# Kernel optimization log

Measured on AMD Instinct MI355X. Metric: run time of the kernel, lower is better.

Reference implementation:

```python
import math
import jax, jax.numpy as jnp
from jax import lax
import numpy as np

D_MODEL = 2048
BATCH = 4
SEQ = 4096
DEPTH = 4

GRID_W = 64
CTX_LEN = 256
EPS = 1e-6
CONV_K = 3
CHUNK = 128
N_BRANCH = 4
BRANCH_WIDTH = D_MODEL // 2
SSD_INNER = BRANCH_WIDTH
SSD_HEAD_DIM = 64
SSD_HEADS = SSD_INNER // SSD_HEAD_DIM
SSD_GROUPS = 4
SSD_STATE = 128
SSD_CONV_CH = SSD_INNER + 2 * SSD_GROUPS * SSD_STATE
POOL_WIDTH = BRANCH_WIDTH
POOL_WINDOWS = (2, 4, 8, 16)
N_POOL = len(POOL_WINDOWS)
POOL_GROUP = POOL_WIDTH // N_POOL
SC_WIDTH = BRANCH_WIDTH
RET_V = BRANCH_WIDTH
RET_HEADS = 8
RET_V_HEAD = RET_V // RET_HEADS
RET_K_HEAD = RET_V_HEAD // 2
RET_QK = RET_HEADS * RET_K_HEAD
ROPE_BASE = 10000.0
D_FF = 256 * ((8 * D_MODEL // 3 + 255) // 256)
SPLIT_SIZES = (SSD_INNER, SSD_CONV_CH, SSD_HEADS, POOL_WIDTH, SC_WIDTH, SC_WIDTH, SC_WIDTH,
               RET_QK, RET_QK, RET_V, RET_V)
IN_COLS = sum(SPLIT_SIZES)
SPLIT_OFFSETS = tuple(int(o) for o in np.cumsum(SPLIT_SIZES)[:-1])


def rmsnorm(x, w):
    xf = x.astype(jnp.float32)
    y = xf * lax.rsqrt(jnp.mean(jnp.square(xf), axis=-1, keepdims=True) + EPS)
    return (y * w).astype(x.dtype)


def head_layernorm(y):
    yf = y.astype(jnp.float32)
    mu = jnp.mean(yf, axis=-1, keepdims=True)
    var = jnp.mean(jnp.square(yf - mu), axis=-1, keepdims=True)
    return ((yf - mu) * lax.rsqrt(var + EPS)).astype(y.dtype)


def modulate(h, shift, scale):
    return h * (1.0 + scale) + shift


def dwconv_centered(u, w):
    k_taps = w.shape[0]
    pad = k_taps // 2
    n = u.shape[1]
    up = jnp.pad(u, ((0, 0), (pad, pad), (0, 0)))
    y = up[:, 0:n] * w[0]
    for j in range(1, k_taps):
        y = y + up[:, j:j + n] * w[j]
    return y


def chunked_scan(q, k, v, log_a, h0):
    bsz, n, nh, dn = q.shape
    dp = v.shape[-1]
    nc = n // CHUNK
    f32 = jnp.float32
    qc = q.astype(f32).reshape(bsz, nc, CHUNK, nh, dn)
    kc = k.astype(f32).reshape(bsz, nc, CHUNK, nh, dn)
    vc = v.astype(f32).reshape(bsz, nc, CHUNK, nh, dp)
    cum = jnp.cumsum(log_a.astype(f32).reshape(bsz, nc, CHUNK, nh), axis=2)
    causal = jnp.tril(jnp.ones((CHUNK, CHUNK), dtype=bool))[None, None, :, :, None]
    seg = cum[:, :, :, None, :] - cum[:, :, None, :, :]
    decay = jnp.exp(jnp.where(causal, seg, -jnp.inf))
    scores = jnp.einsum('bcihn,bcjhn->bcijh', qc, kc) * decay
    y_intra = jnp.einsum('bcijh,bcjhp->bcihp', scores, vc)
    last = cum[:, :, -1:, :]
    w_in = jnp.exp(last - cum)
    states = jnp.einsum('bcjhn,bcjhp->bchnp', kc * w_in[..., None], vc)
    chunk_decay = jnp.exp(last[:, :, 0, :])

    def step(h, inp):
        s, d = inp
        return h * d[:, :, None, None] + s, h

    h_final, h_enter = lax.scan(step, h0.astype(f32),
                                (jnp.moveaxis(states, 1, 0), jnp.moveaxis(chunk_decay, 1, 0)))
    h_enter = jnp.moveaxis(h_enter, 0, 1)
    y_inter = jnp.einsum('bcihn,bchnp->bcihp', qc, h_enter) * jnp.exp(cum)[..., None]
    y = (y_intra + y_inter).reshape(bsz, n, nh, dp)
    return y.astype(q.dtype), h_final


def bidir_scan(q, k, v_f, v_b, la_f, la_b, h0_f, h0_b):
    y_f, h_f = chunked_scan(q, k, v_f, la_f, h0_f)
    fl = lambda a: jnp.flip(a, axis=1)
    y_b, h_b = chunked_scan(fl(q), fl(k), fl(v_b), fl(la_b), h0_b)
    return y_f + fl(y_b), h_f, h_b


def axial_rope(t, rows):
    dh = t.shape[-1]
    half = dh // 2
    quarter = half // 2
    f32 = jnp.float32
    row = jnp.repeat(jnp.arange(rows), GRID_W).astype(f32)
    col = jnp.tile(jnp.arange(GRID_W), rows).astype(f32)
    inv = ROPE_BASE ** (-jnp.arange(quarter, dtype=f32) / quarter)

    def rot(xp, pos):
        ang = pos[:, None] * inv[None, :]
        cos = jnp.cos(ang)[None, :, None, :]
        sin = jnp.sin(ang)[None, :, None, :]
        x1 = xp[..., :quarter].astype(f32)
        x2 = xp[..., quarter:].astype(f32)
        return jnp.concatenate([x1 * cos - x2 * sin, x1 * sin + x2 * cos], axis=-1)

    return jnp.concatenate([rot(t[..., :half], row), rot(t[..., half:], col)], axis=-1).astype(t.dtype)


def multiscale_pool(u, pool_w, pool_scale):
    bsz, n, _ = u.shape
    f32 = jnp.float32
    g = u.reshape(bsz, n, N_POOL, POOL_GROUP).astype(f32)
    cs = jnp.pad(jnp.cumsum(g, axis=1), ((0, 0), (1, 0), (0, 0), (0, 0)))
    t = jnp.arange(n)
    means = []
    for gi, win in enumerate(POOL_WINDOWS):
        lo = jnp.clip(t - win // 2, 0, n)
        hi = jnp.clip(t - win // 2 + win, 0, n)
        csg = cs[:, :, gi]
        s = csg[:, hi] - csg[:, lo]
        means.append(s / (hi - lo).astype(f32)[None, :, None])
    pooled = (jnp.stack(means, axis=2) - g).astype(u.dtype)
    y = jnp.einsum('blgc,gcd->blgd', pooled, pool_w)
    return y.reshape(bsz, n, POOL_WIDTH) * pool_scale


def stream_features(h, lp, rows):
    bsz, n, _ = h.shape
    f32 = jnp.float32
    u = h @ lp['w_in']
    z, xbc, dt_raw, pool_in, sc_b, sc_c, sc_x, rq, rk, rv, rg = jnp.split(u, SPLIT_OFFSETS, axis=-1)
    xbc = jax.nn.silu(dwconv_centered(xbc, lp['ssd_conv_w']) + lp['ssd_conv_b'])
    xs, bm, cm = jnp.split(xbc, (SSD_INNER, SSD_INNER + SSD_GROUPS * SSD_STATE), axis=-1)
    xh = xs.reshape(bsz, n, SSD_HEADS, SSD_HEAD_DIM)
    rep = SSD_HEADS // SSD_GROUPS
    bm = jnp.repeat(bm.reshape(bsz, n, SSD_GROUPS, SSD_STATE), rep, axis=2)
    cm = jnp.repeat(cm.reshape(bsz, n, SSD_GROUPS, SSD_STATE), rep, axis=2)
    dt = jax.nn.softplus(dt_raw.astype(f32)[:, :, None, :] + lp['ssd_dt_bias'].astype(f32))
    a = -jnp.exp(lp['ssd_a_log'].astype(f32))
    la = dt * a
    v = xh[:, :, None] * dt[..., None]
    ssd = (cm, bm, v[:, :, 0], v[:, :, 1], la[:, :, 0], la[:, :, 1])
    q = rq.reshape(bsz, n, RET_HEADS, RET_K_HEAD) * (RET_K_HEAD ** -0.5)
    k = rk.reshape(bsz, n, RET_HEADS, RET_K_HEAD)
    if rows is not None:
        q = axial_rope(q, rows)
        k = axial_rope(k, rows)
    vr = rv.reshape(bsz, n, RET_HEADS, RET_V_HEAD)
    la_r = jnp.broadcast_to(jax.nn.log_sigmoid(lp['ret_decay_logit'].astype(f32)), (bsz, n, 2, RET_HEADS))
    ret = (q, k, vr, vr, la_r[:, :, 0], la_r[:, :, 1])
    return dict(ssd=ssd, ret=ret, xh=xh, z=z, pool_in=pool_in, sc=(sc_b, sc_c, sc_x), rg=rg)


def mixer_out(h, f, y_ssd_scan, y_ret_scan, lp):
    bsz, n, _ = h.shape
    y = (y_ssd_scan + f['xh'] * lp['ssd_d'][:, None]).reshape(bsz, n, SSD_INNER)
    y_ssd = rmsnorm(y * jax.nn.silu(f['z']), lp['ssd_norm_w'])
    y_pool = multiscale_pool(f['pool_in'], lp['pool_w'], lp['pool_scale'])
    sc_b, sc_c, sc_x = f['sc']
    y_sc = sc_b * dwconv_centered(sc_c * sc_x, lp['sconv_w'])
    y_ret = jax.nn.silu(f['rg']) * head_layernorm(y_ret_scan).reshape(bsz, n, RET_V)
    merged = None
    for i, yb in enumerate((y_ssd, y_pool, y_sc, y_ret)):
        gate = jax.nn.sigmoid(h @ lp['w_gate'][i] + lp['b_gate'][i])
        term = gate * (yb @ lp['w_branch'][i])
        merged = term if merged is None else merged + term
    return merged @ lp['w_o']


def conv_ffn(h, lp):
    u = dwconv_centered(h @ lp['ffn_up'], lp['ffn_conv_w']) + lp['ffn_conv_b']
    a, b = jnp.split(u, 2, axis=-1)
    return (jax.nn.silu(a) * b) @ lp['ffn_down']


def setup_inputs(seed: int = 0) -> dict:
    key = jax.random.key(seed)
    k = jax.random.split(key, 28)
    f32 = jnp.float32
    L, D = DEPTH, D_MODEL

    def nrm(kk, shape, scale):
        return jax.random.normal(kk, shape, f32) * scale

    def gain(kk, shape):
        return 1.0 + nrm(kk, shape, 0.02)

    dt0 = jnp.exp(jax.random.uniform(k[11], (L, 2, SSD_HEADS), f32, math.log(1e-3), math.log(1e-1)))
    gam = 1.0 - jnp.exp2(-(5.0 + jnp.arange(RET_HEADS, dtype=f32)))
    gam_logit = jnp.log(gam) - jnp.log1p(-gam)
    return {
        'x': nrm(k[0], (BATCH, SEQ, D), 1.0),
        'c': nrm(k[1], (BATCH, D), 1.0),
        'ctx': nrm(k[2], (BATCH, CTX_LEN, D), 1.0),
        'c_ctx': nrm(k[3], (D,), 1.0),
        'w_mod': nrm(k[4], (L, D, 6 * D), 0.5 * D ** -0.5),
        'b_mod': nrm(k[5], (L, 6 * D), 0.01),
        'norm1_w': gain(k[6], (L, D)),
        'w_in': nrm(k[7], (L, D, IN_COLS), D ** -0.5),
        'ssd_conv_w': nrm(k[8], (L, CONV_K, SSD_CONV_CH), CONV_K ** -0.5),
        'ssd_conv_b': nrm(k[9], (L, SSD_CONV_CH), 0.01),
        'ssd_a_log': jnp.log(jax.random.uniform(k[10], (L, 2, SSD_HEADS), f32, 1.0, 16.0)),
        'ssd_dt_bias': dt0 + jnp.log(-jnp.expm1(-dt0)),
        'ssd_d': 1.0 + nrm(k[12], (L, SSD_HEADS), 0.1),
        'ssd_norm_w': gain(k[13], (L, SSD_INNER)),
        'pool_w': nrm(k[14], (L, N_POOL, POOL_GROUP, POOL_GROUP), POOL_GROUP ** -0.5),
        'pool_scale': gain(k[15], (L, POOL_WIDTH)),
        'sconv_w': nrm(k[16], (L, CONV_K, SC_WIDTH), CONV_K ** -0.5),
        'ret_decay_logit': jnp.broadcast_to(gam_logit, (L, 2, RET_HEADS)) + nrm(k[17], (L, 2, RET_HEADS), 0.05),
        'w_branch': nrm(k[18], (L, N_BRANCH, BRANCH_WIDTH, D), BRANCH_WIDTH ** -0.5),
        'w_gate': nrm(k[19], (L, N_BRANCH, D, D), D ** -0.5),
        'b_gate': nrm(k[20], (L, N_BRANCH, D), 0.01),
        'w_o': nrm(k[21], (L, D, D), D ** -0.5),
        'norm2_w': gain(k[22], (L, D)),
        'ffn_up': nrm(k[23], (L, D, 2 * D_FF), D ** -0.5),
        'ffn_conv_w': nrm(k[24], (L, CONV_K, 2 * D_FF), CONV_K ** -0.5),
        'ffn_conv_b': nrm(k[25], (L, 2 * D_FF), 0.01),
        'ffn_down': nrm(k[26], (L, D_FF, D), D_FF ** -0.5),
        'final_norm_w': gain(k[27], (D,)),
    }


def reference(x, c, ctx, c_ctx, w_mod, b_mod, norm1_w, w_in, ssd_conv_w, ssd_conv_b, ssd_a_log,
              ssd_dt_bias, ssd_d, ssd_norm_w, pool_w, pool_scale, sconv_w, ret_decay_logit,
              w_branch, w_gate, b_gate, w_o, norm2_w, ffn_up, ffn_conv_w, ffn_conv_b, ffn_down,
              final_norm_w):
    bsz, n_lat, _ = x.shape
    rows = n_lat // GRID_W
    xl, xc = x, ctx
    ssd0 = jnp.zeros((bsz, SSD_HEADS, SSD_STATE, SSD_HEAD_DIM), jnp.float32)
    ret0 = jnp.zeros((bsz, RET_HEADS, RET_K_HEAD, RET_V_HEAD), jnp.float32)
# ... rest of the reference not shown
```

## Files before the change

### kernel.hip

```cpp
#include <hip/hip_runtime.h>
#include <cstdio>
#include <cstdint>

#ifndef MK_PER_PHASE
#define MK_PER_PHASE 0
#endif

namespace pg8 {
#define PG8_LAS __attribute__((address_space(3)))
typedef unsigned short bf16_t;
typedef short bf16x8 __attribute__((ext_vector_type(8)));
typedef float f32x4 __attribute__((ext_vector_type(4)));
typedef unsigned u32x4 __attribute__((ext_vector_type(4)));
constexpr int BM = 256, BK = 64, HALF = 128, HTB = HALF * BK * 2, STAGE_BYTES = 8 * HTB, NXCD = 8, WGM = 8;

__host__ __device__ __forceinline__ int lds_byte(int r, int c) { const int st = (r >> 4) * 2 + (c >> 5), rr = r & 15, cc = c & 31, ob = rr * 64 + cc * 2; return st * 1024 + (ob ^ (((ob >> 9) & 1) << 5)); }
__host__ __device__ __forceinline__ void stage_rc(int b, int& R, int& C) { const int st = b / 1024, sb = b % 1024, swz = sb ^ (((sb >> 9) & 1) << 5); R = (st >> 1) * 16 + swz / 64; C = (st & 1) * 32 + (swz % 64) / 2; }
__host__ __device__ __forceinline__ int perm32(int rho) { const int n = rho >> 4, i = rho & 15; return 8 * (i >> 2) + 4 * n + (i & 3); }

struct Unit { int pm, pn, sub; };
struct Gemm { const char* A; const char* B; size_t a_tile, a_pn, a_sub, b_tile, b_sub; int lda, ldb, K; };

template <int NSUB> struct TileOrder {
    int nM, nN, nwg, G, c, wgm;
    __device__ __forceinline__ void init(int nM_, int nN_, int G_, int c_, int wgm_ = 4) { nM = nM_; nN = nN_; nwg = nM * nN; G = G_; c = c_; wgm = wgm_; }
    __device__ __forceinline__ bool next(int i, Unit& u) const {
        const int sub = i % NSUB; const long L = (long)(i / NSUB) * G + c; if (L >= nwg) return false;
        int wgid = (int)L; { const int q = nwg / NXCD, r = nwg % NXCD, xcd = wgid % NXCD, off = wgid / NXCD; wgid = (xcd < r ? xcd * (q + 1) : r * (q + 1) + (xcd - r) * q) + off; }
        const int nig = wgm * nN, gid = wgid / nig, fm = gid * wgm, gsz = (nM - fm) < wgm ? (nM - fm) : wgm;
        u.pm = fm + ((wgid % nig) % gsz); u.pn = (wgid % nig) / gsz; u.sub = sub; return true;
    }
};

template <int NSUB> struct SplitOrder {
    int nM, nN, pm0, G, c;
    __device__ __forceinline__ void init(int nM_, int nN_, int pm0_, int G_, int c_) { nM = nM_; nN = nN_; pm0 = pm0_; G = G_; c = c_; }
    __device__ __forceinline__ bool next(int i, Unit& u) const {
        const int j = i * G + c; if (j >= nM * nN * NSUB) return false;
        const int tile = j / NSUB; u.sub = j % NSUB; u.pm = pm0 + tile / nN; u.pn = tile % nN; return true;
    }
};
typedef __bf16 bf16x2_t __attribute__((ext_vector_type(2)));
typedef float f32x2_t __attribute__((ext_vector_type(2)));
__device__ __forceinline__ unsigned cvt_pk_bf16(float lo, float hi) { const f32x2_t v = {lo, hi}; return __builtin_bit_cast(unsigned, __builtin_convertvector(v, bf16x2_t)); }

template <class Epi, class Sched>
__device__ __forceinline__ void gemm_phase(PG8_LAS unsigned char* lds, const Gemm g, const Sched& S, const Epi& E) {
    int tid_ = threadIdx.x; asm volatile("" : "+v"(tid_));
    const int tid = tid_, wid = __builtin_amdgcn_readfirstlane(tid >> 6), lane = tid & 63, wr = wid >> 2, wc = wid & 3, fr = lane & 15, fq = lane >> 4;
    const int K = g.K, nt = K / BK;
    unsigned voffA[2], voffB[2];
#pragma unroll
    for (int i = 0; i < 2; ++i) { int R, C; stage_rc(tid * 16 + i * 8192, R, C); const int Rb = Epi::PERM ? ((R & ~31) + perm32(R & 31)) : R;
        voffA[i] = (unsigned)(R * g.lda + C) * 2u; voffB[i] = (unsigned)(Rb * g.ldb + C) * 2u; }
    const size_t kstep = (size_t)(BK * 2);
    const size_t hstepA = (size_t)HALF * g.lda * 2, hstepB = (size_t)HALF * g.ldb * 2;
    const unsigned ldsw = (unsigned)wid * 1024u;
    const int aoff = lds_byte(wr * 64 + fr, fq * 8), boff = lds_byte(wc * 32 + fr, fq * 8);
#define PG8_SA(b, h) (((b) * 2 + (h)) * HTB)
#define PG8_SB(b, h) ((4 + (b) * 2 + (h)) * HTB)
#define PG8_STAGE(bufoff, gbase, voff) do { _Pragma("unroll") for (int _i = 0; _i < 2; ++_i) \
        __builtin_amdgcn_global_load_lds((const unsigned*)((const char*)(gbase) + (voff)[_i]), (PG8_LAS unsigned*)(lds + (bufoff) + ldsw + _i * 8192), 16, 0, 0); } while (0)
#define PG8_LDA(dst, b, h) do { _Pragma("unroll") for (int m = 0; m < 4; ++m) _Pragma("unroll") for (int k = 0; k < 2; ++k) dst[m][k] = *(const PG8_LAS bf16x8*)(lds + PG8_SA(b, h) + aoff + m * 2048 + k * 1024); } while (0)
#define PG8_LDB(dst, b, h) do { _Pragma("unroll") for (int n = 0; n < 2; ++n) _Pragma("unroll") for (int k = 0; k < 2; ++k) dst[n][k] = *(const PG8_LAS bf16x8*)(lds + PG8_SB(b, h) + boff + n * 2048 + k * 1024); } while (0)
#define PG8_MMA(ai, bj, At, Bt) do { __builtin_amdgcn_s_setprio(1); _Pragma("unroll") for (int m = 0; m < 4; ++m) _Pragma("unroll") for (int n = 0; n < 2; ++n) _Pragma("unroll") for (int k = 0; k < 2; ++k) \
        acc[ai][bj][m][n] = __builtin_amdgcn_mfma_f32_16x16x32_bf16(Bt[n][k], At[m][k], acc[ai][bj][m][n], 0, 0, 0); __builtin_amdgcn_s_setprio(0); } while (0)
#define PG8_WAIT_V(n) asm volatile("s_waitcnt vmcnt(" #n ")" ::: "memory")
#define PG8_WAIT_L(n) asm volatile("s_waitcnt lgkmcnt(" #n ")" ::: "memory")
#define PG8_BAR __builtin_amdgcn_s_barrier()
#define PG8_SCHED __builtin_amdgcn_sched_barrier(0)
    Unit cur, nxt; int ui = 0;
    if (!S.next(0, cur)) return;
    if constexpr (Epi::PRE) E.pre(lds, cur, wid, lane, 0);
    f32x4 acc[2][2][4][2];
#pragma unroll
    for (int a = 0; a < 2; ++a)
#pragma unroll
        for (int b = 0; b < 2; ++b)
#pragma unroll
            for (int m = 0; m < 4; ++m)
#pragma unroll
                for (int n = 0; n < 2; ++n) acc[a][b][m][n] = (f32x4){0.f, 0.f, 0.f, 0.f};
    bf16x8 At[4][2], B0[2][2], B1[2][2];
    const char* cA = g.A + (size_t)cur.pm * g.a_tile + (size_t)cur.pn * g.a_pn + (size_t)cur.sub * g.a_sub;
    const char* cB = g.B + (size_t)cur.pn * g.b_tile + (size_t)cur.sub * g.b_sub;
    PG8_STAGE(PG8_SB(0, 0), cB, voffB); PG8_STAGE(PG8_SB(0, 1), cB + hstepB, voffB); PG8_STAGE(PG8_SA(0, 0), cA, voffA); PG8_STAGE(PG8_SA(0, 1), cA + hstepA, voffA);
    if (wr == 1) PG8_BAR;
    PG8_WAIT_V(2); PG8_BAR;
    PG8_STAGE(PG8_SB(1, 0), cB + kstep, voffB); PG8_STAGE(PG8_SA(1, 0), cA + kstep, voffA); PG8_STAGE(PG8_SB(1, 1), cB + hstepB + kstep, voffB);
    PG8_WAIT_V(6); PG8_BAR;
    for (;;) {
        const bool has_next = S.next(ui + 1, nxt);
        const char* nA = has_next ? g.A + (size_t)nxt.pm * g.a_tile + (size_t)nxt.pn * g.a_pn + (size_t)nxt.sub * g.a_sub : cA;
        const char* nB = has_next ? g.B + (size_t)nxt.pn * g.b_tile + (size_t)nxt.sub * g.b_sub : cB;
        for (int t = 0; t < nt; t += 2) {
            const bool last = (t == nt - 2);
            const char* a1 = cA + (size_t)(t + 1) * kstep;
            const char* a2 = last ? nA : cA + (size_t)(t + 2) * kstep; const char* b2 = last ? nB : cB + (size_t)(t + 2) * kstep;
            const char* a3 = a2 + kstep; const char* b3 = b2 + kstep;
            PG8_LDB(B0, 0, 0); PG8_LDB(B1, 0, 1); PG8_SCHED; PG8_LDA(At, 0, 0); PG8_STAGE(PG8_SA(1, 1), a1 + hstepA, voffA);
            PG8_WAIT_V(8); PG8_WAIT_L(0); PG8_BAR; PG8_MMA(0, 0, At, B0); PG8_MMA(0, 1, At, B1); PG8_BAR; PG8_SCHED;
            PG8_LDA(At, 0, 1); PG8_STAGE(PG8_SB(0, 0), b2, voffB); PG8_STAGE(PG8_SB(0, 1), b2 + hstepB, voffB); PG8_STAGE(PG8_SA(0, 0), a2, voffA);
            PG8_WAIT_V(8); PG8_WAIT_L(0); PG8_BAR; PG8_MMA(1, 0, At, B0); PG8_MMA(1, 1, At, B1); PG8_BAR; PG8_SCHED;
            PG8_LDB(B0, 1, 0); PG8_LDB(B1, 1, 1); PG8_SCHED; PG8_LDA(At, 1, 0); PG8_STAGE(PG8_SA(0, 1), a2 + hstepA, voffA);
            PG8_WAIT_V(8); PG8_WAIT_L(0); PG8_BAR; PG8_MMA(0, 0, At, B0); PG8_MMA(0, 1, At, B1); PG8_BAR; PG8_SCHED;
            PG8_LDA(At, 1, 1); PG8_STAGE(PG8_SB(1, 0), b3, voffB); PG8_STAGE(PG8_SB(1, 1), b3 + hstepB, voffB); PG8_STAGE(PG8_SA(1, 0), a3, voffA);
            PG8_WAIT_V(8); PG8_WAIT_L(0); PG8_BAR; PG8_MMA(1, 0, At, B0); PG8_MMA(1, 1, At, B1); PG8_BAR; PG8_SCHED;
        }
        if (wr == 0) PG8_BAR;
        bool zero_acc = true;
        if constexpr (Epi::PRE) E(acc, cur, wr, wc, fr, fq, lds, ui & 1);
        else if constexpr (Epi::CHAIN) zero_acc = E(acc, cur, wr, wc, fr, fq); else E(acc, cur, wr, wc, fr, fq);
        if (!has_next) break;
        if (zero_acc) {
#pragma unroll
        for (int a = 0; a < 2; ++a)
#pragma unroll
            for (int b = 0; b < 2; ++b)
#pragma unroll
                for (int m = 0; m < 4; ++m)
#pragma unroll
                    for (int n = 0; n < 2; ++n) acc[a][b][m][n] = (f32x4){0.f, 0.f, 0.f, 0.f};
        }
        cur = nxt; cA = nA; cB = nB; ++ui;
        if constexpr (Epi::PRE) E.pre(lds, cur, wid, lane, ui & 1);
        if (wr == 1) PG8_BAR;
    }
    PG8_WAIT_V(0);
    PG8_BAR;
#undef PG8_SA
#undef PG8_SB
#undef PG8_STAGE
#undef PG8_LDA
#undef PG8_LDB
#undef PG8_MMA
#undef PG8_WAIT_V
#undef PG8_WAIT_L
#undef PG8_BAR
#undef PG8_SCHED
}
}

constexpr int NWAVES = 8;
constexpr int D = 2048, NB = 4, SEQ = 4096, CTX = 256, DEPTH = 4;
constexpr int ML = NB * SEQ;
constexpr int MC = NB * CTX;
constexpr int M = ML + MC;
constexpr int UC = 10240;
constexpr int NIG = 10496 + 8192;
constexpr int DFF = 5632, UPC = 2 * DFF;
constexpr int IN_COLS = 10256;
constexpr float EPS = 1e-6f;
constexpr int U_Z = 0, U_XBC = 1024, U_POOL = 3072, U_SCB = 4096, U_SCC = 5120, U_SCX = 6144, U_RQ = 7168, U_RK = 7680, U_RV = 8192, U_RG = 9216;

constexpr size_t MiB = 1u << 20;
constexpr size_t WS_CTL = 0, CTL_ZERO_BYTES = 128 * 1024;
constexpr size_t WS_MOD = 1 * MiB;
constexpr size_t WS_ROPE = WS_MOD + (size_t)DEPTH * 5 * 12288 * 4;
constexpr size_t WS_X = 2 * MiB;
constexpr size_t WS_H = WS_X + 136 * MiB;
constexpr size_t WS_WIG = WS_H + 68 * MiB;
constexpr size_t WS_WB = WS_WIG + 73 * MiB;
constexpr size_t WS_WO = WS_WB + 16 * MiB;
constexpr size_t WS_WUP = WS_WO + 8 * MiB;
constexpr size_t WS_WDN = WS_WUP + 44 * MiB;
constexpr size_t WS_WPOOL = WS_WDN + 22 * MiB;
constexpr size_t W_SPAN = WS_WPOOL + 1 * MiB - WS_WIG;
constexpr size_t WS_U = WS_WIG + 2 * W_SPAN;
constexpr size_t WS_DT = WS_U + 340 * MiB;
constexpr size_t WS_G = WS_DT + 2 * MiB;
constexpr size_t WS_UP = WS_U;
constexpr size_t WS_CUMA = WS_G + 140 * MiB;
constexpr size_t WS_DTA = WS_CUMA + 4 * MiB;
constexpr size_t WS_PART = WS_G + 152 * MiB;
constexpr size_t WS_XBCA = WS_G + 272 * MiB;
constexpr size_t WS_RQK = WS_XBCA + 68 * MiB;
constexpr size_t WS_YS = WS_RQK + 34 * MiB;
constexpr size_t WS_YB = WS_YS + 136 * MiB;
constexpr size_t WS_POOLED = WS_YB + 136 * MiB;
constexpr size_t WS_MERGED = WS_POOLED + 34 * MiB;
constexpr size_t WS_MRG32 = WS_XBCA;
constexpr size_t WS_ACT = WS_XBCA;
constexpr size_t WS_END = WS_MERGED + 68 * MiB;
static_assert(WS_UP + (size_t)M * UPC * 2 <= WS_XBCA, "UP overlay");
static_assert(WS_DTA + 4 * MiB <= WS_PART && WS_PART + 32 * MiB <= WS_XBCA, "PART");
static_assert(WS_UP + (size_t)M * UPC * 2 <= WS_CUMA && WS_DTA + 4 * MiB <= WS_XBCA && (size_t)2 * 16 * M * 4 <= 4 * MiB, "cum/dt arrays");
static_assert(WS_ACT + (size_t)M * DFF * 2 <= WS_YB, "ACT overlay");
static_assert(WS_MRG32 + (size_t)M * D * 4 <= WS_YS + 34 * MiB, "MRG32 overlay");
static_assert(WS_ROPE + 8192 <= WS_X, "mod/rope");
constexpr size_t YS_STRIDE = (size_t)M * 1024;

constexpr int CW_TMO = 0, CW_CODE = 1, CW_BAR = 4096, CW_Q = 16384, CW_FIN = 20480;

constexpr int RING_OFF = 0, RING_BYTES = 131072;
constexpr int LDSCTL_OFF = RING_BYTES, MISC_OFF = LDSCTL_OFF + 320;
constexpr int LDS_BYTES = 147456;

#define GAS __attribute__((address_space(1)))
#define LAS __attribute__((address_space(3)))
typedef unsigned short bf16;
typedef unsigned v4u __attribute__((ext_vector_type(4)));
typedef unsigned v2u __attribute__((ext_vector_type(2)));
typedef float f32x4 __attribute__((ext_vector_type(4)));
typedef float f32x16 __attribute__((ext_vector_type(16)));
typedef short bf16x8 __attribute__((ext_vector_type(8)));
typedef GAS unsigned gu32;
#define RLX_AGENT __ATOMIC_RELAXED, __HIP_MEMORY_SCOPE_AGENT
#define LDS_WAIT() asm volatile("s_waitcnt lgkmcnt(0)" ::: "memory")
// ... 551 lines not shown
    __syncthreads();
#undef SCAN_PREFETCH
}

__device__ __forceinline__ void phase_fin(Frame& F, int l, int nrows) {
    frame_refresh(F);
    const bf16* U = (const bf16*)(F.ws + WS_U); const bf16* YS = (const bf16*)(F.ws + WS_YS); bf16* YB = (bf16*)(F.ws + WS_YB);
    const float* nw = F.in[I_SSDNW] + (size_t)l * 1024; const float* dskp = F.in[I_SSDD] + (size_t)l * 16; const bf16* XBCA = (const bf16*)(F.ws + WS_XBCA);
    const int gw = F.bid * NWAVES + F.wave, NGW = F.G * NWAVES, lane = F.lane;
    for (int row = gw; row < nrows; row += NGW) {
        {
            float g[2][8]; float ss = 0.f;
#pragma unroll
            for (int k = 0; k < 2; ++k) { const int c = k * 512 + 8 * lane; float yf[8], yb[8], z[8];
                unpack8(*(const v4u*)(YS + (size_t)row * 1024 + c), yf); unpack8(*(const v4u*)(YS + YS_STRIDE + (size_t)row * 1024 + c), yb); unpack8(*(const v4u*)(U + (size_t)row * UC + U_Z + c), z);
                float xs[8]; unpack8(*(const v4u*)(XBCA + (size_t)row * 2048 + c), xs); const float dsk = dskp[c >> 6];
#pragma unroll
                for (int e = 0; e < 8; ++e) { g[k][e] = (yf[e] + yb[e] + dsk * xs[e]) * siluf_(z[e]); ss += g[k][e] * g[k][e]; } }
            const float rs = rsqrtf(wave_sum(ss) * (1.0f / 1024.0f) + EPS);
#pragma unroll
            for (int k = 0; k < 2; ++k) { const int c = k * 512 + 8 * lane; float wv[8], o[8]; ld8f(nw + c, wv);
#pragma unroll
                for (int e = 0; e < 8; ++e) o[e] = g[k][e] * rs * wv[e];
                *(v4u*)(YB + (size_t)row * 1024 + c) = pack8(o); }
        }
        {
            const int c = 16 * lane; float v[16];
            { float a[8], b2[8]; unpack8(*(const v4u*)(YS + 2 * YS_STRIDE + (size_t)row * 1024 + c), a); unpack8(*(const v4u*)(YS + 3 * YS_STRIDE + (size_t)row * 1024 + c), b2);
#pragma unroll
              for (int e = 0; e < 8; ++e) v[e] = a[e] + b2[e];
              unpack8(*(const v4u*)(YS + 2 * YS_STRIDE + (size_t)row * 1024 + c + 8), a); unpack8(*(const v4u*)(YS + 3 * YS_STRIDE + (size_t)row * 1024 + c + 8), b2);
#pragma unroll
              for (int e = 0; e < 8; ++e) v[8 + e] = a[e] + b2[e]; }
            float s = 0.f;
#pragma unroll
            for (int e = 0; e < 16; ++e) s += v[e];
            s += __shfl_xor(s, 1); s += __shfl_xor(s, 2); s += __shfl_xor(s, 4);
            const float mu = s * (1.0f / 128.0f); float q = 0.f;
#pragma unroll
            for (int e = 0; e < 16; ++e) { v[e] -= mu; q += v[e] * v[e]; }
            q += __shfl_xor(q, 1); q += __shfl_xor(q, 2); q += __shfl_xor(q, 4);
            const float rs = rsqrtf(q * (1.0f / 128.0f) + EPS);
            float g0[8], g1[8], o0[8], o1[8]; unpack8(*(const v4u*)(U + (size_t)row * UC + U_RG + c), g0); unpack8(*(const v4u*)(U + (size_t)row * UC + U_RG + c + 8), g1);
#pragma unroll
            for (int e = 0; e < 8; ++e) { o0[e] = siluf_(g0[e]) * v[e] * rs; o1[e] = siluf_(g1[e]) * v[8 + e] * rs; }
            *(v4u*)(YB + 3 * YS_STRIDE + (size_t)row * 1024 + c) = pack8(o0); *(v4u*)(YB + 3 * YS_STRIDE + (size_t)row * 1024 + c + 8) = pack8(o1);
        }
    }
}

__device__ __forceinline__ v4u ldedge(const bf16* EDGE, int blk, int j, int h, int c, bool ok) { return ok ? *(const v4u*)(EDGE + ((size_t)(blk * 4 + j) * 2 + h) * DFF + c) : (v4u){0u, 0u, 0u, 0u}; }
__device__ __forceinline__ void phase_ffnfix(Frame& F, int l, int nrows) {
    frame_refresh(F);
    const bf16* EDGE = (const bf16*)(F.ws + WS_UP); bf16* ACT = (bf16*)(F.ws + WS_ACT);
    const int gw = F.bid * NWAVES + F.wave, NGW = F.G * NWAVES, lane = F.lane;
    const int ntask = (nrows / 64) * 11;
    for (int task = gw; task < ntask; task += NGW) {
        const int blk = task / 11, cb = task % 11, c = cb * 512 + lane * 8, r0 = blk * 64; int s0, s1; seq_bounds(r0, s0, s1);
        const bool hp = r0 > s0, hn = r0 + 64 < s1;
        float wa0[8], wa1[8], wa2[8], ba[8], wb0[8], wb1[8], wb2[8], bb[8];
        const float* cw = F.in[I_FFNCW] + (size_t)l * 3 * UPC; const float* cbp = F.in[I_FFNCB] + (size_t)l * UPC;
        v4u ra[6], rb[6];
        ra[0] = ldedge(EDGE, blk - 1, 3, 0, c, hp); ra[1] = ldedge(EDGE, blk, 0, 0, c, true); ra[2] = ldedge(EDGE, blk, 1, 0, c, true);
        ra[3] = ldedge(EDGE, blk, 2, 0, c, true); ra[4] = ldedge(EDGE, blk, 3, 0, c, true); ra[5] = ldedge(EDGE, blk + 1, 0, 0, c, hn);
        rb[0] = ldedge(EDGE, blk - 1, 3, 1, c, hp); rb[1] = ldedge(EDGE, blk, 0, 1, c, true); rb[2] = ldedge(EDGE, blk, 1, 1, c, true);
        rb[3] = ldedge(EDGE, blk, 2, 1, c, true); rb[4] = ldedge(EDGE, blk, 3, 1, c, true); rb[5] = ldedge(EDGE, blk + 1, 0, 1, c, hn);
        ld8f(cw + c, wa0); ld8f(cw + UPC + c, wa1); ld8f(cw + 2 * UPC + c, wa2); ld8f(cbp + c, ba);
        ld8f(cw + DFF + c, wb0); ld8f(cw + UPC + DFF + c, wb1); ld8f(cw + 2 * UPC + DFF + c, wb2); ld8f(cbp + DFF + c, bb);
#pragma unroll
        for (int j = 0; j < 2; ++j) {
            float p[8], q[8], n[8], o[8], a[8];
            unpack8(ra[3 * j], p); unpack8(ra[3 * j + 1], q); unpack8(ra[3 * j + 2], n);
#pragma unroll
            for (int e = 0; e < 8; ++e) a[e] = siluf_(wa0[e] * p[e] + wa1[e] * q[e] + wa2[e] * n[e] + ba[e]);
            unpack8(rb[3 * j], p); unpack8(rb[3 * j + 1], q); unpack8(rb[3 * j + 2], n);
#pragma unroll
            for (int e = 0; e < 8; ++e) o[e] = a[e] * (wb0[e] * p[e] + wb1[e] * q[e] + wb2[e] * n[e] + bb[e]);
            *(v4u*)(ACT + (size_t)(r0 + 63 * j) * DFF + c) = pack8(o);
        }
    }
}

using pg8::f32x4; using pg8::Unit; using pg8::HALF; using pg8::BM;
struct EpiInGate {
    static constexpr bool PERM = true, CHAIN = false, PRE = false;
    bf16* U; float* DT; unsigned char* G; const float* bg; int pn0;
    __device__ __forceinline__ void operator()(const f32x4 (&acc)[2][2][4][2], const Unit& u, int wr, int wc, int fr, int fq) const {
        const int row0 = u.pm * BM + wr * 64 + fr, pn = u.pn + pn0;
        if (pn < 40) {
            const int col0 = pn * BM + wc * 32 + 8 * fq;
#pragma unroll
            for (int ai = 0; ai < 2; ++ai)
#pragma unroll
                for (int m = 0; m < 4; ++m) { bf16* rowp = U + (size_t)(row0 + ai * HALF + m * 16) * UC + col0;
#pragma unroll
                    for (int bj = 0; bj < 2; ++bj) { const f32x4 v0 = acc[ai][bj][m][0], v1 = acc[ai][bj][m][1];
                        v4u w; w.x = pg8::cvt_pk_bf16(v0[0], v0[1]); w.y = pg8::cvt_pk_bf16(v0[2], v0[3]); w.z = pg8::cvt_pk_bf16(v1[0], v1[1]); w.w = pg8::cvt_pk_bf16(v1[2], v1[3]);
                        *(v4u*)(rowp + bj * HALF) = w; } }
        } else if (pn == 40) {
            if (wc == 0 && fq < 2) {
#pragma unroll
                for (int ai = 0; ai < 2; ++ai)
#pragma unroll
                    for (int m = 0; m < 4; ++m) { float* rp = DT + (size_t)(row0 + ai * HALF + m * 16) * 16 + 8 * fq; *(f32x4*)rp = acc[ai][0][m][0]; *(f32x4*)(rp + 4) = acc[ai][0][m][1]; }
            }
        } else {
            const int col0 = (pn - 41) * BM + wc * 32 + 8 * fq;
            f32x4 bv[2][2];
#pragma unroll
            for (int bj = 0; bj < 2; ++bj)
#pragma unroll
                for (int n = 0; n < 2; ++n) bv[bj][n] = *(const f32x4*)(bg + col0 + bj * HALF + 4 * n) * -1.44269504f;
            constexpr float QC = 1.0f / 255.99f;
#pragma unroll
            for (int ai = 0; ai < 2; ++ai)
#pragma unroll
                for (int m = 0; m < 4; ++m) { unsigned char* rowp = G + (size_t)(row0 + ai * HALF + m * 16) * 8192 + col0;
#pragma unroll
                    for (int bj = 0; bj < 2; ++bj) {
                        unsigned q[8];
#pragma unroll
                        for (int e = 0; e < 4; ++e) {
                            const float e0 = __builtin_amdgcn_exp2f(__builtin_fmaf(acc[ai][bj][m][0][e], -1.44269504f, bv[bj][0][e])), e1 = __builtin_amdgcn_exp2f(__builtin_fmaf(acc[ai][bj][m][1][e], -1.44269504f, bv[bj][1][e]));
                            q[e] = (unsigned)__builtin_amdgcn_rcpf(__builtin_fmaf(e0, QC, QC)); q[4 + e] = (unsigned)__builtin_amdgcn_rcpf(__builtin_fmaf(e1, QC, QC)); }
                        v2u w; w.x = q[0] | (q[1] << 8) | (q[2] << 16) | (q[3] << 24); w.y = q[4] | (q[5] << 8) | (q[6] << 16) | (q[7] << 24);
                        *(v2u*)(rowp + bj * HALF) = w; } }
        }
    }
};
template <bool SCALE> struct EpiBf16 {
    static constexpr bool PERM = true, CHAIN = false, PRE = false;
    bf16* O; int ldc; const float* scale;
    __device__ __forceinline__ int operator()(const f32x4 (&acc)[2][2][4][2], const Unit& u, int wr, int wc, int fr, int fq) const {
        const int row0 = u.pm * BM + wr * 64 + fr, col0 = u.pn * BM + wc * 32 + 8 * fq;
        f32x4 sv[2][2];
        if (SCALE) {
#pragma unroll
            for (int bj = 0; bj < 2; ++bj)
#pragma unroll
                for (int n = 0; n < 2; ++n) sv[bj][n] = *(const f32x4*)(scale + col0 + bj * HALF + 4 * n);
        }
#pragma unroll
        for (int ai = 0; ai < 2; ++ai)
#pragma unroll
            for (int m = 0; m < 4; ++m) { bf16* rowp = O + (size_t)(row0 + ai * HALF + m * 16) * ldc + col0;
#pragma unroll
                for (int bj = 0; bj < 2; ++bj) { f32x4 v0 = acc[ai][bj][m][0], v1 = acc[ai][bj][m][1];
                    if (SCALE) { v0 = v0 * sv[bj][0]; v1 = v1 * sv[bj][1]; }
                    v4u w; w.x = pg8::cvt_pk_bf16(v0[0], v0[1]); w.y = pg8::cvt_pk_bf16(v0[2], v0[3]); w.z = pg8::cvt_pk_bf16(v1[0], v1[1]); w.w = pg8::cvt_pk_bf16(v1[2], v1[3]);
                    *(v4u*)(rowp + bj * HALF) = w; } }
        return 16;
    }
};
struct EpiFfn {
    static constexpr bool PERM = true, CHAIN = false, PRE = true;
    bf16* ACT; bf16* EDGE; const float* cw; const float* cb;
    static __device__ __forceinline__ float fshr1(float t, float x, float w) { asm("v_fmac_f32_dpp %0, %1, %2 row_shr:1 row_mask:0xf bank_mask:0xf bound_ctrl:0" : "+v"(t) : "v"(x), "v"(w)); return t; }
    static __device__ __forceinline__ float fshl1(float t, float x, float w) { asm("v_fmac_f32_dpp %0, %1, %2 row_shl:1 row_mask:0xf bank_mask:0xf bound_ctrl:0" : "+v"(t) : "v"(x), "v"(w)); return t; }
    static __device__ __forceinline__ float fror1(float t, float x, float w) { asm("v_fmac_f32_dpp %0, %1, %2 row_ror:1 row_mask:0xf bank_mask:0xf" : "+v"(t) : "v"(x), "v"(w)); return t; }
    static __device__ __forceinline__ float fror15(float t, float x, float w) { asm("v_fmac_f32_dpp %0, %1, %2 row_ror:15 row_mask:0xf bank_mask:0xf" : "+v"(t) : "v"(x), "v"(w)); return t; }
    template <int M> static __device__ __forceinline__ f32x4 conv4(const f32x4 (&x)[4][2], int n, const f32x4 (&w)[4], const f32x4 we0, const f32x4 we2) {
        f32x4 r;
#pragma unroll
        for (int e = 0; e < 4; ++e) { const float c = x[M][n][e];
            float t = __builtin_fmaf(w[1][e], c, w[3][e]);
            t = fshr1(t, c, w[0][e]);
            t = fshl1(t, c, w[2][e]);
            if (M > 0) t = fror1(t, x[M > 0 ? M - 1 : 0][n][e], we0[e]);
            if (M < 3) t = fror15(t, x[M < 3 ? M + 1 : 3][n][e], we2[e]);
            r[e] = t; }
        return r;
    }
    template <int M> __device__ __forceinline__ v2u act4(const f32x4 (&xa)[4][2], const f32x4 (&xb)[4][2], int n, const f32x4 (&wa)[4], const f32x4 (&wb)[4], const f32x4 wae0, const f32x4 wae2, const f32x4 wbe0, const f32x4 wbe2) const {
        const f32x4 va = conv4<M>(xa, n, wa, wae0, wae2), vb = conv4<M>(xb, n, wb, wbe0, wbe2);
        float o[4];
#pragma unroll
        for (int e = 0; e < 4; ++e) o[e] = va[e] * __builtin_amdgcn_rcpf(1.0f + __builtin_amdgcn_exp2f(va[e] * -1.44269504f)) * vb[e];
        v2u r; r.x = pk2(o[0], o[1]); r.y = pk2(o[2], o[3]); return r;
    }
    static constexpr int WOFF = 131072 + 320 + 2048;
    __device__ __forceinline__ void pre(PG8_LAS unsigned char* lds, const Unit& u, int wid, int lane, int par) const {
        if (wid < 4) {
            const int a = 2 * wid + (lane >> 5), k = a & 3;
            const float* src = (k < 3 ? cw + k * UPC : cb) + (a >> 2) * DFF + u.pn * 128 + (lane & 31) * 4;
            __builtin_amdgcn_global_load_lds((const unsigned*)src, (PG8_LAS unsigned*)(lds + WOFF + par * 4096 + wid * 1024), 16, 0, 0);
        }
    }
    __device__ __forceinline__ void operator()(const f32x4 (&acc)[2][2][4][2], const Unit& u, int wr, int wc, int fr, int fq, PG8_LAS unsigned char* lds, int par) const {
        const int row0 = u.pm * BM + wr * 64 + fr, c0 = u.pn * 128 + wc * 32 + 8 * fq;
        const float e0 = fr == 0 ? 1.f : 0.f, e15 = fr == 15 ? 1.f : 0.f;
#pragma unroll
        for (int ai = 0; ai < 2; ++ai) {
            const int blk = u.pm * 4 + ai * 2 + wr;
            if (fr < 2 || fr >= 14) {
                const int j = fr < 2 ? fr : fr - 12;
                const f32x4 a0 = fr < 2 ? acc[ai][0][0][0] : acc[ai][0][3][0], a1 = fr < 2 ? acc[ai][0][0][1] : acc[ai][0][3][1];
                const f32x4 b0 = fr < 2 ? acc[ai][1][0][0] : acc[ai][1][3][0], b1 = fr < 2 ? acc[ai][1][0][1] : acc[ai][1][3][1];
                bf16* ep = EDGE + ((size_t)(blk * 4 + j) * 2) * DFF + c0;
                v4u w; w.x = pk2(a0[0], a0[1]); w.y = pk2(a0[2], a0[3]); w.z = pk2(a1[0], a1[1]); w.w = pk2(a1[2], a1[3]); *(v4u*)ep = w;
                w.x = pk2(b0[0], b0[1]); w.y = pk2(b0[2], b0[3]); w.z = pk2(b1[0], b1[1]); w.w = pk2(b1[2], b1[3]); *(v4u*)(ep + DFF) = w;
            }
        }
        __builtin_amdgcn_sched_barrier(0);
        const PG8_LAS float* wl = (const PG8_LAS float*)(lds + WOFF + par * 4096) + wc * 32 + 8 * fq;
#pragma unroll
        for (int ai = 0; ai < 2; ++ai) {
            v2u carry[4];
#pragma unroll
            for (int n = 0; n < 2; ++n) {
                f32x4 wa[4], wb[4];
#pragma unroll
                for (int k = 0; k < 4; ++k) { wa[k] = *(const PG8_LAS f32x4*)(wl + k * 128 + 4 * n); wb[k] = *(const PG8_LAS f32x4*)(wl + (4 + k) * 128 + 4 * n); }
                const f32x4 wae0 = wa[0] * e0, wae2 = wa[2] * e15, wbe0 = wb[0] * e0, wbe2 = wb[2] * e15;
                v2u r[4];
                r[0] = act4<0>(acc[ai][0], acc[ai][1], n, wa, wb, wae0, wae2, wbe0, wbe2); r[1] = act4<1>(acc[ai][0], acc[ai][1], n, wa, wb, wae0, wae2, wbe0, wbe2);
                r[2] = act4<2>(acc[ai][0], acc[ai][1], n, wa, wb, wae0, wae2, wbe0, wbe2); r[3] = act4<3>(acc[ai][0], acc[ai][1], n, wa, wb, wae0, wae2, wbe0, wbe2);
#pragma unroll
                for (int m = 0; m < 4; ++m) {
                    if (n == 0) carry[m] = r[m];
                    else { v4u w; w.x = carry[m].x; w.y = carry[m].y; w.z = r[m].x; w.w = r[m].y; *(v4u*)(ACT + (size_t)(row0 + ai * HALF + m * 16) * DFF + c0) = w; }
                }
                __builtin_amdgcn_sched_barrier(0);
            }
        }
    }
};
struct EpiBranch {
    static constexpr bool PERM = true, CHAIN = true, PRE = false;
    const unsigned char* G; bf16* MERGED; int skip;
    static __device__ __forceinline__ void deq8(const v2u w, float (&g)[8]) {
        g[0] = (float)(w.x & 0xffu); g[1] = (float)((w.x >> 8) & 0xffu); g[2] = (float)((w.x >> 16) & 0xffu); g[3] = (float)(w.x >> 24);
        g[4] = (float)(w.y & 0xffu); g[5] = (float)((w.y >> 8) & 0xffu); g[6] = (float)((w.y >> 16) & 0xffu); g[7] = (float)(w.y >> 24);
#pragma unroll
        for (int e = 0; e < 8; ++e) g[e] = (g[e] + 0.5f) * (1.0f / 256.0f);
    }
    __device__ __forceinline__ bool operator()(f32x4 (&acc)[2][2][4][2], const Unit& u, int wr, int wc, int fr, int fq) const {
        const int row0 = u.pm * BM + wr * 64 + fr, col0 = u.pn * BM + wc * 32 + 8 * fq, sub = u.sub;
        const int subn = sub < 3 ? sub + 1 : sub;
        if (skip) return sub == 3;
        v2u gv[2][4][2], hv[2][4][2];
#pragma unroll
        for (int ai = 0; ai < 2; ++ai)
#pragma unroll
            for (int m = 0; m < 4; ++m)
#pragma unroll
                for (int bj = 0; bj < 2; ++bj) { const unsigned char* gp = G + (size_t)(row0 + ai * HALF + m * 16) * 8192 + col0 + bj * HALF;
                    gv[ai][m][bj] = *(const v2u*)(gp + sub * 2048); hv[ai][m][bj] = *(const v2u*)(gp + subn * 2048); }
#pragma unroll
        for (int ai = 0; ai < 2; ++ai)
#pragma unroll
            for (int m = 0; m < 4; ++m)
#pragma unroll
                for (int bj = 0; bj < 2; ++bj) {
                    float g[8], h[8]; deq8(gv[ai][m][bj], g); deq8(hv[ai][m][bj], h);
                    if (sub < 3) {
#pragma unroll
                        for (int e = 0; e < 8; ++e) g[e] = g[e] * __builtin_amdgcn_rcpf(h[e]);
                    }
                    f32x4& v0 = acc[ai][bj][m][0]; f32x4& v1 = acc[ai][bj][m][1];
                    v0[0] *= g[0]; v0[1] *= g[1]; v0[2] *= g[2]; v0[3] *= g[3]; v1[0] *= g[4]; v1[1] *= g[5]; v1[2] *= g[6]; v1[3] *= g[7];
                    if (sub == 3) { v4u w; w.x = pg8::cvt_pk_bf16(v0[0], v0[1]); w.y = pg8::cvt_pk_bf16(v0[2], v0[3]); w.z = pg8::cvt_pk_bf16(v1[0], v1[1]); w.w = pg8::cvt_pk_bf16(v1[2], v1[3]);
                        *(v4u*)(MERGED + (size_t)(row0 + ai * HALF + m * 16) * 2048 + col0 + bj * HALF) = w; }
                }
        return sub == 3;
    }
};
struct EpiResid {
    static constexpr bool PERM = false, CHAIN = false, PRE = false;
    float* X; const float* modl; int goff, skip;
    __device__ __forceinline__ void operator()(const f32x4 (&acc)[2][2][4][2], const Unit& u, int wr, int wc, int fr, int fq) const {
        if (skip) return;
        const int row0 = u.pm * BM + wr * 64 + fr, col0 = u.pn * BM + wc * 32 + 4 * fq;
        const float* gp = modl + (size_t)(u.pm < 64 ? (u.pm >> 4) : 4) * 12288 + goff + col0;
        f32x4 gv[2][2];
#pragma unroll
        for (int bj = 0; bj < 2; ++bj)
#pragma unroll
            for (int n = 0; n < 2; ++n) gv[bj][n] = *(const f32x4*)(gp + bj * HALF + n * 16);
#pragma unroll
        for (int ai = 0; ai < 2; ++ai) {
            f32x4 xv[4][2][2];
#pragma unroll
            for (int m = 0; m < 4; ++m)
#pragma unroll
                for (int bj = 0; bj < 2; ++bj)
#pragma unroll
                    for (int n = 0; n < 2; ++n) xv[m][bj][n] = *(const f32x4*)(X + (size_t)(row0 + ai * HALF + m * 16) * D + col0 + bj * HALF + n * 16);
#pragma unroll
            for (int m = 0; m < 4; ++m)
#pragma unroll
                for (int bj = 0; bj < 2; ++bj)
#pragma unroll
                    for (int n = 0; n < 2; ++n) *(f32x4*)(X + (size_t)(row0 + ai * HALF + m * 16) * D + col0 + bj * HALF + n * 16) = xv[m][bj][n] + gv[bj][n] * acc[ai][bj][m][n];
        }
    }
};

struct EpiPart {
    static constexpr bool PERM = false, CHAIN = false, PRE = false;
    float* PART; const float* modl; int goff;
    __device__ __forceinline__ int operator()(const f32x4 (&acc)[2][2][4][2], const Unit& u, int wr, int wc, int fr, int fq) const {
        const int row0 = (u.pm - 64) * BM + wr * 64 + fr, col0 = u.pn * BM + wc * 32 + 4 * fq;
        const float* gp = modl + (size_t)4 * 12288 + goff + col0;
        float* P = PART + (size_t)u.sub * MC * D;
        f32x4 gv[2][2];
#pragma unroll
        for (int bj = 0; bj < 2; ++bj)
#pragma unroll
            for (int n = 0; n < 2; ++n) gv[bj][n] = *(const f32x4*)(gp + bj * HALF + n * 16);
#pragma unroll
        for (int ai = 0; ai < 2; ++ai)
#pragma unroll
            for (int m = 0; m < 4; ++m)
#pragma unroll
                for (int bj = 0; bj < 2; ++bj)
#pragma unroll
                    for (int n = 0; n < 2; ++n) *(f32x4*)(P + (size_t)(row0 + ai * HALF + m * 16) * D + col0 + bj * HALF + n * 16) = gv[bj][n] * acc[ai][bj][m][n];
        return 32;
    }
};

constexpr int NPH = 11;
constexpr int N_PHASES = 1 + DEPTH * NPH + 1;

__global__ void __launch_bounds__(NWAVES * 64, 2) fwd_kernel(Args args) {
    extern __shared__ __attribute__((aligned(16))) unsigned char lds_raw[];
    Frame F;
    F.lds = (LAS unsigned char*)lds_raw;
    F.tid = threadIdx.x; F.lane = F.tid & 63; F.wave = __builtin_amdgcn_readfirstlane(F.tid >> 6);
    F.G = gridDim.x; F.bid = blockIdx.x; F.ws = args.ws; F.in = args.in;
#if defined(PROBE_K)
    F.variant = args.variant;
#else
    F.variant = 0;
#endif
    gu32* ctl = (gu32*)(args.ws + WS_CTL);
    for (int u = F.tid; u < (LDS_BYTES - LDSCTL_OFF) / 4; u += NWAVES * 64) ((LAS unsigned*)(F.lds + LDSCTL_OFF))[u] = 0u;
    __syncthreads();
    XcdBarrier bar; bar.bar = (unsigned*)(ctl + CW_BAR); bar.x = 0; bar.st = nullptr;
    if (!MK_PER_PHASE && args.ph_hi - args.ph_lo > 1) bar = xcd_barrier_post((unsigned*)(ctl + CW_BAR), (volatile LAS unsigned*)(F.lds + MISC_OFF) + 8);
    const int lo = args.ph_lo, hi = args.ph_hi;
#ifndef PH_MASK
#define PH_MASK 0xFFFF
#endif
#define EN(b) (((PH_MASK) >> (b)) & 1)
#define IN(k) (lo <= (k) && (k) < hi)
#define SEAM(k) do { if (!MK_PER_PHASE && IN((k) + 1)) xcd_barrier(bar); } while (0)

    if (EN(11) && IN(0)) { phase_mod(F); steal_convert(F, 0, 0, true); SEAM(0); }

    for (int l = 0; l < DEPTH; ++l) {
        const int p0 = 1 + l * NPH;
        const int nrows = (l == DEPTH - 1) ? ML : M;
        const int nMp = nrows / 256;
        const float* modl = (const float*)(F.ws + WS_MOD) + (size_t)l * 5 * 12288;
        const unsigned char* wb = F.ws + (size_t)(l & 1) * W_SPAN;
        const bool cv = l + 1 < DEPTH;
        if (EN(0) && IN(p0 + 0)) {
            if (l == 0) phase_norm<true>(F, l, F.in[I_NORM1] + (size_t)l * D, 0, 2048, M);
            else phase_norm<false>(F, l, F.in[I_NORM1] + (size_t)l * D, 0, 2048, M, true);
            SEAM(p0 + 0);
        }
        if (EN(1) && IN(p0 + 1)) {
            const bool two = (nrows == ML);
            {
                pg8::Gemm g{(const char*)(F.ws + WS_H), (const char*)(wb + WS_WIG), (size_t)256 * D * 2, 0, 0, (size_t)256 * D * 2, 0, D, D, D};
                pg8::TileOrder<1> S; S.init(M / 256, two ? 41 : NIG / 256, F.G, F.bid);
                EpiInGate E{(bf16*)(F.ws + WS_U), (float*)(F.ws + WS_DT), (unsigned char*)(F.ws + WS_G), F.in[I_BGATE] + (size_t)l * 4 * 2048, 0};
                pg8::gemm_phase(F.lds + RING_OFF, g, S, E);
            }
            if (two) {
                pg8::Gemm g{(const char*)(F.ws + WS_H), (const char*)(wb + WS_WIG) + (size_t)41 * 256 * D * 2, (size_t)256 * D * 2, 0, 0, (size_t)256 * D * 2, 0, D, D, D};
                pg8::TileOrder<1> S; S.init(ML / 256, 32, F.G, F.bid);
                EpiInGate E{(bf16*)(F.ws + WS_U), (float*)(F.ws + WS_DT), (unsigned char*)(F.ws + WS_G), F.in[I_BGATE] + (size_t)l * 4 * 2048, 41};
                pg8::gemm_phase(F.lds + RING_OFF, g, S, E);
            }
            if (cv) steal_convert(F, l + 1, 1 + l * 6 + 0, false);
            SEAM(p0 + 1);
        }
        if (EN(2) && IN(p0 + 2)) { phase_pre(F, l); SEAM(p0 + 2); }
        if (EN(3) && IN(p0 + 3)) {
            const int nscan = 192;
// ... 110 lines not shown
```

Measured before the change: 12.81 ms.

## Tile gate buffer per MFMA fragment and drop LDS weight prefetch in FFN epilogue

```diff
diff --git a/kernel.hip b/kernel.hip
--- a/kernel.hip
+++ b/kernel.hip
@@ -71,7 +71,6 @@
 #define PG8_SCHED __builtin_amdgcn_sched_barrier(0)
     Unit cur, nxt; int ui = 0;
     if (!S.next(0, cur)) return;
-    if constexpr (Epi::PRE) E.pre(lds, cur, wid, lane, 0);
     f32x4 acc[2][2][4][2];
 #pragma unroll
     for (int a = 0; a < 2; ++a)
@@ -109,8 +108,7 @@
         }
         if (wr == 0) PG8_BAR;
         bool zero_acc = true;
-        if constexpr (Epi::PRE) E(acc, cur, wr, wc, fr, fq, lds, ui & 1);
-        else if constexpr (Epi::CHAIN) zero_acc = E(acc, cur, wr, wc, fr, fq); else E(acc, cur, wr, wc, fr, fq);
+        if constexpr (Epi::CHAIN) zero_acc = E(acc, cur, wr, wc, fr, fq); else E(acc, cur, wr, wc, fr, fq);
         if (!has_next) break;
         if (zero_acc) {
 #pragma unroll
@@ -123,7 +121,6 @@
                     for (int n = 0; n < 2; ++n) acc[a][b][m][n] = (f32x4){0.f, 0.f, 0.f, 0.f};
         }
         cur = nxt; cA = nA; cB = nB; ++ui;
-        if constexpr (Epi::PRE) E.pre(lds, cur, wid, lane, ui & 1);
         if (wr == 1) PG8_BAR;
     }
     PG8_WAIT_V(0);
@@ -841,8 +838,9 @@
 }
 
 using pg8::f32x4; using pg8::Unit; using pg8::HALF; using pg8::BM;
+__device__ __forceinline__ size_t gate_off(int pm, int gt, int wave, int frag, int lane) { return ((((size_t)pm * 32 + gt) * 8 + wave) * 16 + frag) * 512 + (size_t)lane * 8; }
 struct EpiInGate {
-    static constexpr bool PERM = true, CHAIN = false, PRE = false;
+    static constexpr bool PERM = true, CHAIN = false;
     bf16* U; float* DT; unsigned char* G; const float* bg; int pn0;
     __device__ __forceinline__ void operator()(const f32x4 (&acc)[2][2][4][2], const Unit& u, int wr, int wc, int fr, int fq) const {
         const int row0 = u.pm * BM + wr * 64 + fr, pn = u.pn + pn0;
@@ -874,7 +872,7 @@
 #pragma unroll
             for (int ai = 0; ai < 2; ++ai)
 #pragma unroll
-                for (int m = 0; m < 4; ++m) { unsigned char* rowp = G + (size_t)(row0 + ai * HALF + m * 16) * 8192 + col0;
+                for (int m = 0; m < 4; ++m) { unsigned char* rowp = G + gate_off(u.pm, pn - 41, wr * 4 + wc, ai * 8 + m * 2, fq * 16 + fr);
 #pragma unroll
                     for (int bj = 0; bj < 2; ++bj) {
                         unsigned q[8];
@@ -883,12 +881,12 @@
                             const float e0 = __builtin_amdgcn_exp2f(__builtin_fmaf(acc[ai][bj][m][0][e], -1.44269504f, bv[bj][0][e])), e1 = __builtin_amdgcn_exp2f(__builtin_fmaf(acc[ai][bj][m][1][e], -1.44269504f, bv[bj][1][e]));
                             q[e] = (unsigned)__builtin_amdgcn_rcpf(__builtin_fmaf(e0, QC, QC)); q[4 + e] = (unsigned)__builtin_amdgcn_rcpf(__builtin_fmaf(e1, QC, QC)); }
                         v2u w; w.x = q[0] | (q[1] << 8) | (q[2] << 16) | (q[3] << 24); w.y = q[4] | (q[5] << 8) | (q[6] << 16) | (q[7] << 24);
-                        *(v2u*)(rowp + bj * HALF) = w; } }
+                        *(v2u*)(rowp + bj * 512) = w; } }
         }
     }
 };
 template <bool SCALE> struct EpiBf16 {
-    static constexpr bool PERM = true, CHAIN = false, PRE = false;
+    static constexpr bool PERM = true, CHAIN = false;
     bf16* O; int ldc; const float* scale;
     __device__ __forceinline__ int operator()(const f32x4 (&acc)[2][2][4][2], const Unit& u, int wr, int wc, int fr, int fq) const {
         const int row0 = u.pm * BM + wr * 64 + fr, col0 = u.pn * BM + wc * 32 + 8 * fq;
@@ -912,21 +910,18 @@
     }
 };
 struct EpiFfn {
-    static constexpr bool PERM = true, CHAIN = false, PRE = true;
+    static constexpr bool PERM = true, CHAIN = false;
     bf16* ACT; bf16* EDGE; const float* cw; const float* cb;
-    static __device__ __forceinline__ float fshr1(float t, float x, float w) { asm("v_fmac_f32_dpp %0, %1, %2 row_shr:1 row_mask:0xf bank_mask:0xf bound_ctrl:0" : "+v"(t) : "v"(x), "v"(w)); return t; }
-    static __device__ __forceinline__ float fshl1(float t, float x, float w) { asm("v_fmac_f32_dpp %0, %1, %2 row_shl:1 row_mask:0xf bank_mask:0xf bound_ctrl:0" : "+v"(t) : "v"(x), "v"(w)); return t; }
-    static __device__ __forceinline__ float fror1(float t, float x, float w) { asm("v_fmac_f32_dpp %0, %1, %2 row_ror:1 row_mask:0xf bank_mask:0xf" : "+v"(t) : "v"(x), "v"(w)); return t; }
-    static __device__ __forceinline__ float fror15(float t, float x, float w) { asm("v_fmac_f32_dpp %0, %1, %2 row_ror:15 row_mask:0xf bank_mask:0xf" : "+v"(t) : "v"(x), "v"(w)); return t; }
+    template <int CTRL> static __device__ __forceinline__ float dpp(float x) { return __builtin_bit_cast(float, __builtin_amdgcn_update_dpp(0, __builtin_bit_cast(int, x), CTRL, 0xf, 0xf, true)); }
     template <int M> static __device__ __forceinline__ f32x4 conv4(const f32x4 (&x)[4][2], int n, const f32x4 (&w)[4], const f32x4 we0, const f32x4 we2) {
         f32x4 r;
 #pragma unroll
         for (int e = 0; e < 4; ++e) { const float c = x[M][n][e];
             float t = __builtin_fmaf(w[1][e], c, w[3][e]);
-            t = fshr1(t, c, w[0][e]);
-            t = fshl1(t, c, w[2][e]);
-            if (M > 0) t = fror1(t, x[M > 0 ? M - 1 : 0][n][e], we0[e]);
-            if (M < 3) t = fror15(t, x[M < 3 ? M + 1 : 3][n][e], we2[e]);
+            t = __builtin_fmaf(w[0][e], dpp<0x111>(c), t);
+            t = __builtin_fmaf(w[2][e], dpp<0x101>(c), t);
+            if (M > 0) t = __builtin_fmaf(we0[e], dpp<0x121>(x[M > 0 ? M - 1 : 0][n][e]), t);
+            if (M < 3) t = __builtin_fmaf(we2[e], dpp<0x12f>(x[M < 3 ? M + 1 : 3][n][e]), t);
             r[e] = t; }
         return r;
     }
@@ -937,15 +932,7 @@
         for (int e = 0; e < 4; ++e) o[e] = va[e] * __builtin_amdgcn_rcpf(1.0f + __builtin_amdgcn_exp2f(va[e] * -1.44269504f)) * vb[e];
         v2u r; r.x = pk2(o[0], o[1]); r.y = pk2(o[2], o[3]); return r;
     }
-    static constexpr int WOFF = 131072 + 320 + 2048;
-    __device__ __forceinline__ void pre(PG8_LAS unsigned char* lds, const Unit& u, int wid, int lane, int par) const {
-        if (wid < 4) {
-            const int a = 2 * wid + (lane >> 5), k = a & 3;
-            const float* src = (k < 3 ? cw + k * UPC : cb) + (a >> 2) * DFF + u.pn * 128 + (lane & 31) * 4;
-            __builtin_amdgcn_global_load_lds((const unsigned*)src, (PG8_LAS unsigned*)(lds + WOFF + par * 4096 + wid * 1024), 16, 0, 0);
-        }
-    }
-    __device__ __forceinline__ void operator()(const f32x4 (&acc)[2][2][4][2], const Unit& u, int wr, int wc, int fr, int fq, PG8_LAS unsigned char* lds, int par) const {
+    __device__ __forceinline__ void operator()(const f32x4 (&acc)[2][2][4][2], const Unit& u, int wr, int wc, int fr, int fq) const {
         const int row0 = u.pm * BM + wr * 64 + fr, c0 = u.pn * 128 + wc * 32 + 8 * fq;
         const float e0 = fr == 0 ? 1.f : 0.f, e15 = fr == 15 ? 1.f : 0.f;
 #pragma unroll
@@ -961,31 +948,27 @@
             }
         }
         __builtin_amdgcn_sched_barrier(0);
-        const PG8_LAS float* wl = (const PG8_LAS float*)(lds + WOFF + par * 4096) + wc * 32 + 8 * fq;
-#pragma unroll
-        for (int ai = 0; ai < 2; ++ai) {
-            v2u carry[4];
-#pragma unroll
-            for (int n = 0; n < 2; ++n) {
-                f32x4 wa[4], wb[4];
-#pragma unroll
-                for (int k = 0; k < 4; ++k) { wa[k] = *(const PG8_LAS f32x4*)(wl + k * 128 + 4 * n); wb[k] = *(const PG8_LAS f32x4*)(wl + (4 + k) * 128 + 4 * n); }
-                const f32x4 wae0 = wa[0] * e0, wae2 = wa[2] * e15, wbe0 = wb[0] * e0, wbe2 = wb[2] * e15;
+#pragma unroll
+        for (int n = 0; n < 2; ++n) {
+            f32x4 wa[4], wb[4];
+#pragma unroll
+            for (int k = 0; k < 3; ++k) { wa[k] = *(const f32x4*)(cw + k * UPC + c0 + 4 * n); wb[k] = *(const f32x4*)(cw + k * UPC + DFF + c0 + 4 * n); }
+            wa[3] = *(const f32x4*)(cb + c0 + 4 * n); wb[3] = *(const f32x4*)(cb + DFF + c0 + 4 * n);
+            const f32x4 wae0 = wa[0] * e0, wae2 = wa[2] * e15, wbe0 = wb[0] * e0, wbe2 = wb[2] * e15;
+#pragma unroll
+            for (int ai = 0; ai < 2; ++ai) {
                 v2u r[4];
                 r[0] = act4<0>(acc[ai][0], acc[ai][1], n, wa, wb, wae0, wae2, wbe0, wbe2); r[1] = act4<1>(acc[ai][0], acc[ai][1], n, wa, wb, wae0, wae2, wbe0, wbe2);
                 r[2] = act4<2>(acc[ai][0], acc[ai][1], n, wa, wb, wae0, wae2, wbe0, wbe2); r[3] = act4<3>(acc[ai][0], acc[ai][1], n, wa, wb, wae0, wae2, wbe0, wbe2);
 #pragma unroll
-                for (int m = 0; m < 4; ++m) {
-                    if (n == 0) carry[m] = r[m];
-                    else { v4u w; w.x = carry[m].x; w.y = carry[m].y; w.z = r[m].x; w.w = r[m].y; *(v4u*)(ACT + (size_t)(row0 + ai * HALF + m * 16) * DFF + c0) = w; }
-                }
-                __builtin_amdgcn_sched_barrier(0);
-            }
+                for (int m = 0; m < 4; ++m) *(v2u*)(ACT + (size_t)(row0 + ai * HALF + m * 16) * DFF + c0 + 4 * n) = r[m];
+            }
+            __builtin_amdgcn_sched_barrier(0);
         }
     }
 };
 struct EpiBranch {
-    static constexpr bool PERM = true, CHAIN = true, PRE = false;
+    static constexpr bool PERM = true, CHAIN = true;
     const unsigned char* G; bf16* MERGED; int skip;
     static __device__ __forceinline__ void deq8(const v2u w, float (&g)[8]) {
         g[0] = (float)(w.x & 0xffu); g[1] = (float)((w.x >> 8) & 0xffu); g[2] = (float)((w.x >> 16) & 0xffu); g[3] = (float)(w.x >> 24);
@@ -1003,8 +986,8 @@
 #pragma unroll
             for (int m = 0; m < 4; ++m)
 #pragma unroll
-                for (int bj = 0; bj < 2; ++bj) { const unsigned char* gp = G + (size_t)(row0 + ai * HALF + m * 16) * 8192 + col0 + bj * HALF;
-                    gv[ai][m][bj] = *(const v2u*)(gp + sub * 2048); hv[ai][m][bj] = *(const v2u*)(gp + subn * 2048); }
+                for (int bj = 0; bj < 2; ++bj) { const int frag = ai * 8 + m * 2 + bj, wave = wr * 4 + wc, ln = fq * 16 + fr;
+                    gv[ai][m][bj] = *(const v2u*)(G + gate_off(u.pm, sub * 8 + u.pn, wave, frag, ln)); hv[ai][m][bj] = *(const v2u*)(G + gate_off(u.pm, subn * 8 + u.pn, wave, frag, ln)); }
 #pragma unroll
         for (int ai = 0; ai < 2; ++ai)
 #pragma unroll
@@ -1025,7 +1008,7 @@
     }
 };
 struct EpiResid {
-    static constexpr bool PERM = false, CHAIN = false, PRE = false;
+    static constexpr bool PERM = false, CHAIN = false;
     float* X; const float* modl; int goff, skip;
     __device__ __forceinline__ void operator()(const f32x4 (&acc)[2][2][4][2], const Unit& u, int wr, int wc, int fr, int fq) const {
         if (skip) return;
@@ -1056,7 +1039,7 @@
 };
 
 struct EpiPart {
-    static constexpr bool PERM = false, CHAIN = false, PRE = false;
+    static constexpr bool PERM = false, CHAIN = false;
     float* PART; const float* modl; int goff;
     __device__ __forceinline__ int operator()(const f32x4 (&acc)[2][2][4][2], const Unit& u, int wr, int wc, int fr, int fq) const {
         const int row0 = (u.pm - 64) * BM + wr * 64 + fr, col0 = u.pn * BM + wc * 32 + 4 * fq;
```

Measured after the change: 12.72 ms. No clear change (-0.7%).
